# Kernel tuning notes

Hardware: AMD Instinct MI355X
Metric: run time of the kernel (lower is better)

The kernel has to match this reference:

```python
import math
import jax, jax.numpy as jnp
from jax import lax
import numpy as np

D_MODEL = 4096
BATCH = 32
SEQ = 256
DEPTH = 4
DEC_BATCH = 2
DEC_SEQ = 4096
PAST_LEN = 512

GRID_W = 64
HEAD_DIM = 128
ATTN_WIDTH = D_MODEL // 2
N_HEADS = ATTN_WIDTH // HEAD_DIM
N_KV_HEADS = N_HEADS // 4
KV_WIDTH = N_KV_HEADS * HEAD_DIM
SSM_WIDTH = D_MODEL // 4
SSM_GROUP = 16
N_SSM_GROUPS = SSM_WIDTH // SSM_GROUP
SSM_STATE = 64
FFT_WIDTH = D_MODEL // 4
N_FFT_GROUPS = 4
FFT_GROUP = FFT_WIDTH // N_FFT_GROUPS
MIX_WIDTH = ATTN_WIDTH + SSM_WIDTH + FFT_WIDTH
IN_SIZES = (ATTN_WIDTH, KV_WIDTH, KV_WIDTH, ATTN_WIDTH, SSM_WIDTH, SSM_WIDTH, FFT_WIDTH, FFT_WIDTH)
IN_WIDTH = 2 * ATTN_WIDTH + 2 * KV_WIDTH + 2 * SSM_WIDTH + 2 * FFT_WIDTH
Q_BLOCK = 128
ROPE_THETA = 10000.0
ROPE_PAIRS = HEAD_DIM // 4
NORM_EPS = 1e-6


def rms_norm(x, g):
    xf = x.astype(jnp.float32)
    y = xf * lax.rsqrt(jnp.mean(xf * xf, axis=-1, keepdims=True) + NORM_EPS)
    return (y * g.astype(jnp.float32)).astype(x.dtype)


def grid_angles(n_tokens):
    rows = n_tokens // GRID_W
    row = jnp.repeat(jnp.arange(rows, dtype=jnp.float32), GRID_W)
    col = jnp.tile(jnp.arange(GRID_W, dtype=jnp.float32), rows)
    inv = ROPE_THETA ** (-jnp.arange(ROPE_PAIRS, dtype=jnp.float32) / ROPE_PAIRS)
    return row[:, None] * inv[None, :], col[:, None] * inv[None, :]


def rope_1d(x, ang):
    r = ang.shape[-1]
    x1, x2 = x[..., :r], x[..., r:]
    cos = jnp.cos(ang)[None, :, None, :]
    sin = jnp.sin(ang)[None, :, None, :]
    return jnp.concatenate([x1 * cos - x2 * sin, x1 * sin + x2 * cos], axis=-1)


def axial_rope(x, row_ang, col_ang):
    half = HEAD_DIM // 2
    xf = x.astype(jnp.float32)
    out = jnp.concatenate([rope_1d(xf[..., :half], row_ang), rope_1d(xf[..., half:], col_ang)], axis=-1)
    return out.astype(x.dtype)


def blocked_attention(q, k, v):
    bsz, lq = q.shape[0], q.shape[1]
    nb = lq // Q_BLOCK
    grp = N_HEADS // N_KV_HEADS
    qb = q.reshape(bsz, nb, Q_BLOCK, N_KV_HEADS, grp, HEAD_DIM).transpose(1, 0, 2, 3, 4, 5)
    scale = HEAD_DIM ** -0.5

    def one_block(qblk):
        s = jnp.einsum('bqkgd,bskd->bkgqs', qblk, k, preferred_element_type=jnp.float32) * scale
        p = jax.nn.softmax(s, axis=-1)
        return jnp.einsum('bkgqs,bskd->bqkgd', p.astype(v.dtype), v)

    o = lax.map(one_block, qb)
    return o.transpose(1, 0, 2, 3, 4, 5).reshape(bsz, lq, N_HEADS * HEAD_DIM)


def zoh(lam_re, lam_im, log_step, b_re, b_im):
    lr = lam_re.astype(jnp.float32)
    li = lam_im.astype(jnp.float32)
    dt = jnp.exp(log_step.astype(jnp.float32))[:, None]
    mag = jnp.exp(lr * dt)
    ang = li * dt
    ab_re, ab_im = mag * jnp.cos(ang), mag * jnp.sin(ang)
    nr, ni = ab_re - 1.0, ab_im
    den = lr * lr + li * li
    f_re = (nr * lr + ni * li) / den
    f_im = (ni * lr - nr * li) / den
    br, bi = b_re.astype(jnp.float32), b_im.astype(jnp.float32)
    bb_re = f_re[..., None] * br - f_im[..., None] * bi
    bb_im = f_re[..., None] * bi + f_im[..., None] * br
    return ab_re, ab_im, bb_re, bb_im


def linrec_combine(e1, e2):
    a1r, a1i, b1r, b1i = e1
    a2r, a2i, b2r, b2i = e2
    return (a2r * a1r - a2i * a1i,
            a2r * a1i + a2i * a1r,
            a2r * b1r - a2i * b1i + b2r,
            a2r * b1i + a2i * b1r + b2i)


def ssm_direction(u, lam_re, lam_im, log_step, b_re, b_im, c_re, c_im, h0_re, h0_im, reverse):
    ab_re, ab_im, bb_re, bb_im = zoh(lam_re, lam_im, log_step, b_re, b_im)
    if reverse:
        u = jnp.flip(u, axis=1)
    bu_re = jnp.einsum('blgc,gpc->blgp', u, bb_re)
    bu_im = jnp.einsum('blgc,gpc->blgp', u, bb_im)
    a_re = jnp.broadcast_to(ab_re, bu_re.shape)
    a_im = jnp.broadcast_to(ab_im, bu_im.shape)
    cum_r, cum_i, s_r, s_i = lax.associative_scan(linrec_combine, (a_re, a_im, bu_re, bu_im), axis=1)
    h0r = h0_re.astype(jnp.float32)[:, None]
    h0i = h0_im.astype(jnp.float32)[:, None]
    h_r = cum_r * h0r - cum_i * h0i + s_r
    h_i = cum_r * h0i + cum_i * h0r + s_i
    y = (jnp.einsum('blgp,gcp->blgc', h_r, c_re.astype(jnp.float32))
         - jnp.einsum('blgp,gcp->blgc', h_i, c_im.astype(jnp.float32)))
    if reverse:
        y = jnp.flip(y, axis=1)
    return y, h_r[:, -1], h_i[:, -1]


def ssm_branch(u, p, h0):
    bsz, length = u.shape[0], u.shape[1]
    uf = u.astype(jnp.float32).reshape(bsz, length, N_SSM_GROUPS, SSM_GROUP)
    y_f, fr, fi = ssm_direction(uf, p['lam_re'][0], p['lam_im'][0], p['log_step'][0], p['b_re'][0], p['b_im'][0],
                                p['c_re'][0], p['c_im'][0], h0[0][0], h0[0][1], False)
    y_b, br, bi = ssm_direction(uf, p['lam_re'][1], p['lam_im'][1], p['log_step'][1], p['b_re'][1], p['b_im'][1],
                                p['c_re'][1], p['c_im'][1], h0[1][0], h0[1][1], True)
    y = ((y_f + y_b).reshape(bsz, length, SSM_WIDTH)
         + p['d_skip'].astype(jnp.float32) * uf.reshape(bsz, length, SSM_WIDTH))
    z = y.astype(u.dtype) @ p['w_glu']
    a, g = jnp.split(z, 2, axis=-1)
    return a * jax.nn.sigmoid(g), ((fr, fi), (br, bi))


def fourier_branch(f, w_fft):
    bsz, length = f.shape[0], f.shape[1]
    fg = f.astype(jnp.float32).reshape(bsz, length, N_FFT_GROUPS, FFT_GROUP)
    mixed = jnp.real(jnp.fft.fft2(fg, axes=(1, 3), norm='ortho'))
    return mixed.reshape(bsz, length, FFT_WIDTH).astype(f.dtype) @ w_fft


def modulated_input(x, cvec, p):
    mod = jax.nn.silu(cvec) @ p['w_mod'] + p['b_mod']
    shift, scale, gate = jnp.split(mod[:, None, :], 3, axis=-1)
    h = rms_norm(x, p['norm_g']) * (1 + scale) + shift
    return h @ p['w_in'], gate


def split_proj(proj):
    idx = np.cumsum(IN_SIZES)[:-1].tolist()
    return jnp.split(proj, idx, axis=-1)


def mixer_layer(x, cvec, p, ctx_k=None, ctx_v=None, h0=None, angles=None):
    bsz, length = x.shape[0], x.shape[1]
    proj, gate = modulated_input(x, cvec, p)
    q, k, v, g_attn, u, g_ssm, f, g_fft = split_proj(proj)
    q = rms_norm(q.reshape(bsz, length, N_HEADS, HEAD_DIM), p['q_norm'])
    k = rms_norm(k.reshape(bsz, length, N_KV_HEADS, HEAD_DIM), p['k_norm'])
    v = v.reshape(bsz, length, N_KV_HEADS, HEAD_DIM)
    if angles is None:
        keys, vals = k, v
        zeros = jnp.zeros((bsz, N_SSM_GROUPS, SSM_STATE), jnp.float32)
        h0 = ((zeros, zeros), (zeros, zeros))
    else:
        q = axial_rope(q, angles[0], angles[1])
        k = axial_rope(k, angles[0], angles[1])
        keys = jnp.concatenate([ctx_k.astype(k.dtype), k], axis=1)
        vals = jnp.concatenate([ctx_v.astype(v.dtype), v], axis=1)
    attn = blocked_attention(q, keys, vals) * jax.nn.silu(g_attn)
    ssm, finals = ssm_branch(u, p, h0)
    ssm = ssm * jax.nn.silu(g_ssm)
    four = fourier_branch(f, p['w_fft']) * jax.nn.silu(g_fft)
    out = jnp.concatenate([attn, ssm.astype(attn.dtype), four.astype(attn.dtype)], axis=-1) @ p['w_out']
    return x + gate * out, k, v, finals


def layer_params(l, norm_g, w_mod, b_mod, w_in, q_norm, k_norm, lam_re, lam_im, log_step,
                 b_re, b_im, c_re, c_im, d_skip, w_glu, w_fft, w_out):
    return dict(norm_g=norm_g[l], w_mod=w_mod[l], b_mod=b_mod[l], w_in=w_in[l],
                q_norm=q_norm[l], k_norm=k_norm[l], lam_re=lam_re[l], lam_im=lam_im[l],
                log_step=log_step[l], b_re=b_re[l], b_im=b_im[l], c_re=c_re[l], c_im=c_im[l],
                d_skip=d_skip[l], w_glu=w_glu[l], w_fft=w_fft[l], w_out=w_out[l])


def setup_inputs(seed: int = 0) -> dict:
    key = jax.random.key(seed)
    ks = jax.random.split(key, 32)
    f32 = jnp.float32

    def nrm(k, shape, s):
        return s * jax.random.normal(k, shape, f32)

    n_idx = jnp.arange(SSM_STATE, dtype=f32)
    ssm_shape = (DEPTH, 2, N_SSM_GROUPS, SSM_STATE)
    state_shape = (DEC_BATCH, DEPTH, N_SSM_GROUPS, SSM_STATE)
    kv_shape = (DEC_BATCH, DEPTH, PAST_LEN, N_KV_HEADS, HEAD_DIM)
    return {
        'x_prompt': nrm(ks[0], (BATCH, SEQ, D_MODEL), 1.0),
        'x_sample': nrm(ks[1], (DEC_BATCH, DEC_SEQ, D_MODEL), 1.0),
        'cache_k': nrm(ks[2], kv_shape, 1.0),
        'cache_v': nrm(ks[3], kv_shape, 1.0),
        'state_fwd_re': nrm(ks[4], state_shape, 0.5),
        'state_fwd_im': nrm(ks[5], state_shape, 0.5),
        'state_bwd_re': nrm(ks[6], state_shape, 0.5),
        'state_bwd_im': nrm(ks[7], state_shape, 0.5),
        'c': nrm(ks[8], (DEC_BATCH, D_MODEL), 1.0),
        'c_ctx': nrm(ks[9], (D_MODEL,), 1.0),
        'norm_g': 1.0 + nrm(ks[10], (DEPTH, D_MODEL), 0.02),
        'w_mod': nrm(ks[11], (DEPTH, D_MODEL, 3 * D_MODEL), 0.5 * D_MODEL ** -0.5),
        'b_mod': nrm(ks[12], (DEPTH, 3 * D_MODEL), 0.01),
        'w_in': nrm(ks[13], (DEPTH, D_MODEL, IN_WIDTH), D_MODEL ** -0.5),
        'q_norm': 1.0 + nrm(ks[14], (DEPTH, HEAD_DIM), 0.02),
        'k_norm': 1.0 + nrm(ks[15], (DEPTH, HEAD_DIM), 0.02),
        'lam_re': -0.5 + nrm(ks[16], ssm_shape, 0.01),
        'lam_im': math.pi * n_idx + nrm(ks[17], ssm_shape, 0.01),
        'log_step': jax.random.uniform(ks[18], (DEPTH, 2, N_SSM_GROUPS), f32,
                                       minval=math.log(1e-3), maxval=math.log(1e-1)),
        'b_re': nrm(ks[19], (DEPTH, 2, N_SSM_GROUPS, SSM_STATE, SSM_GROUP), (2 * SSM_GROUP) ** -0.5),
        'b_im': nrm(ks[20], (DEPTH, 2, N_SSM_GROUPS, SSM_STATE, SSM_GROUP), (2 * SSM_GROUP) ** -0.5),
        'c_re': nrm(ks[21], (DEPTH, 2, N_SSM_GROUPS, SSM_GROUP, SSM_STATE), (2 * SSM_STATE) ** -0.5),
# ... rest of the reference not shown
```

## Files before the change

### kernel.hip

```cpp
#include <hip/hip_runtime.h>
#include <cstdio>
#include <cstdint>

#ifndef MK_ONE_LAUNCH
#define MK_ONE_LAUNCH 1
#endif

#ifndef GEMM1_ALIGN
#define GEMM1_ALIGN true
#endif
#ifndef DUP_MASK
#define DUP_MASK 0
#endif
#define DUP(k) for (int rep_ = 0; rep_ < (((DUP_MASK) >> (k)) & 1) + 1; ++rep_)
#define LAS __attribute__((address_space(3)))
#define GAS __attribute__((address_space(1)))
typedef unsigned short bf16;
typedef unsigned v4u __attribute__((ext_vector_type(4)));
typedef unsigned v2u __attribute__((ext_vector_type(2)));
typedef float f32x4 __attribute__((ext_vector_type(4)));
typedef float f32x2 __attribute__((ext_vector_type(2)));
typedef short bf16x8 __attribute__((ext_vector_type(8)));
typedef short s16x4 __attribute__((ext_vector_type(4)));
typedef float f32x16 __attribute__((ext_vector_type(16)));

constexpr int DM = 4096, NTOK = 16384, NCTX = 8192, DEPTH = 4, INW = 9216;
constexpr int OFF_K = 2048, OFF_V = 2560, OFF_GA = 3072, OFF_U = 5120, OFF_GS = 6144, OFF_F = 7168, OFF_GF = 8192;
constexpr float NORM_EPS = 1e-6f;
constexpr size_t OUT_NEWK = 67108864, OUT_NEWV = 83886080, OUT_FRE = 100663296, OUT_FIM = 101187584, OUT_BRE = 101711872, OUT_BIM = 102236160;

constexpr size_t MiB = 1u << 20;
constexpr size_t WS_CTL = 0, CTL_ZERO_BYTES = 1 * MiB;
constexpr size_t WS_MOD = 1 * MiB;
constexpr size_t WS_ROPE = 2 * MiB;
constexpr size_t WS_A16 = 3 * MiB;
constexpr size_t WS_D1 = 4 * MiB;
constexpr size_t WS_D2C = 5 * MiB;
constexpr size_t WS_CK = 6 * MiB;
constexpr size_t WS_CV = 10 * MiB;
constexpr size_t WS_PMAT = 14 * MiB;
constexpr size_t WS_KG = 46 * MiB;
constexpr size_t WS_D2L = 110 * MiB;
constexpr size_t WS_WGLU = 174 * MiB;
constexpr size_t WS_WFFT = 190 * MiB;
constexpr size_t WS_WOUT = 198 * MiB;
constexpr size_t WS_WIN = 326 * MiB;
constexpr size_t WS_H = 614 * MiB;
constexpr size_t WS_PROJ = 742 * MiB;
constexpr size_t WS_MIX = 1030 * MiB;
constexpr size_t WS_A2 = 1158 * MiB;
constexpr size_t WS_SBUF = 1222 * MiB;
constexpr size_t WS_YSSM = 1286 * MiB;
constexpr size_t WS_Z1L = 1318 * MiB;
constexpr size_t WS_Z1C = 1350 * MiB;
constexpr size_t WS_MIXED = 1382 * MiB;
constexpr size_t WS_DELTA = 1414 * MiB;
constexpr size_t WS_XBF = 1542 * MiB;
constexpr size_t WS_XBF2 = 1702 * MiB;
constexpr size_t WS_KC = 1670 * MiB;
constexpr size_t WS_VC = 1686 * MiB;
constexpr size_t WS_DELTA2 = 1830 * MiB;
constexpr size_t WS_END = 1958 * MiB;
constexpr int CW_BAR = 4096;

constexpr int LDS_BYTES = 147456;
constexpr int MISC_OFF = 143360;
constexpr int NWAVES = 8;

#define LDS_WAIT() asm volatile("s_waitcnt lgkmcnt(0)" ::: "memory")
#define VM_WAIT() asm volatile("s_waitcnt vmcnt(0)" ::: "memory")
#define RLX_AGENT __ATOMIC_RELAXED, __HIP_MEMORY_SCOPE_AGENT

__device__ __forceinline__ int tid_of(int wv) { int t = wv * 64 + (int)__builtin_amdgcn_mbcnt_hi(~0u, __builtin_amdgcn_mbcnt_lo(~0u, 0u)); asm volatile("" : "+v"(t)); return t; }
__device__ __forceinline__ unsigned cvt_pk_bf16(float lo, float hi) { unsigned r; asm volatile("v_cvt_pk_bf16_f32 %0, %1, %2" : "=v"(r) : "v"(lo), "v"(hi)); return r; }
__device__ __forceinline__ float bf_lo(unsigned w) { return __uint_as_float(w << 16); }
__device__ __forceinline__ float bf_hi(unsigned w) { return __uint_as_float(w & 0xffff0000u); }
__device__ __forceinline__ float silu_f(float x) { return x * __builtin_amdgcn_rcpf(1.0f + __expf(-x)); }
__device__ __forceinline__ float sigmoid_f(float x) { return __builtin_amdgcn_rcpf(1.0f + __expf(-x)); }
__device__ __forceinline__ float shflx(float v, int lane, int o) { return __int_as_float(__builtin_amdgcn_ds_bpermute((lane ^ o) << 2, __float_as_int(v))); }
__device__ __forceinline__ float wave_sum(float v, int lane) {
#pragma unroll
    for (int o = 1; o < 64; o <<= 1) v += shflx(v, lane, o);
    return v;
}

namespace pg8 {
constexpr int BM = 256, BK = 64, HALF = 128, HTB = HALF * BK * 2, STAGE_BYTES = 8 * HTB, NXCD = 8, WGM = 8;
__host__ __device__ __forceinline__ int lds_byte(int r, int c) { const int st = (r >> 4) * 2 + (c >> 5), rr = r & 15, cc = c & 31, ob = rr * 64 + cc * 2; return st * 1024 + (ob ^ (((ob >> 9) & 1) << 5)); }
// ... 112 lines not shown
    __device__ __forceinline__ void operator()(const f32x4 (&acc)[2][2][4][2], const Unit& u, int wr, int wc, int fr, int fq) const {
        const int pn = u.pn; const bool gate = (pn >= 12 && pn < 20) || (pn >= 24 && pn < 28) || (pn >= 32); const bool isu = (pn >= 20 && pn < 24);
        const int row0 = u.pm * BM + wr * 64 + fr, col0 = pn * BM + wc * 32 + 8 * fq;
#pragma unroll
        for (int ai = 0; ai < 2; ++ai)
#pragma unroll
            for (int m = 0; m < 4; ++m) { const int row = row0 + ai * HALF + m * 16;
#pragma unroll
                for (int bj = 0; bj < 2; ++bj) { f32x4 v0 = acc[ai][bj][m][0], v1 = acc[ai][bj][m][1];
                    if (gate) {
#pragma unroll
                        for (int j = 0; j < 4; ++j) { v0[j] = silu_f(v0[j]); v1[j] = silu_f(v1[j]); } }
                    v4u w; w.x = cvt_pk_bf16(v0[0], v0[1]); w.y = cvt_pk_bf16(v0[2], v0[3]); w.z = cvt_pk_bf16(v1[0], v1[1]); w.w = cvt_pk_bf16(v1[2], v1[3]);
                    const int col = col0 + bj * HALF;
                    bf16* dst;
                    if (isu) { const int g = (col - OFF_U) >> 4, c0 = col & 15; dst = a2 + ((size_t)(g * 1024 + (row >> 4)) * 512 + (row & 15) * 16 + c0); }
                    else dst = proj + (size_t)row * INW + col;
                    *(v4u*)dst = w; } }
    }
};
struct EpiBf16 {
    static constexpr bool PERM = true;
    float scale;
    __device__ __forceinline__ void operator()(const f32x4 (&acc)[2][2][4][2], const Unit& u, int wr, int wc, int fr, int fq) const {
        bf16* base = (bf16*)u.c; const int ldc = u.ldc; const int row0 = wr * 64 + fr, col0 = wc * 32 + 8 * fq;
#pragma unroll
        for (int ai = 0; ai < 2; ++ai)
#pragma unroll
            for (int m = 0; m < 4; ++m) { bf16* rowp = base + (size_t)(row0 + ai * HALF + m * 16) * ldc + col0;
#pragma unroll
                for (int bj = 0; bj < 2; ++bj) { const f32x4 v0 = acc[ai][bj][m][0] * scale, v1 = acc[ai][bj][m][1] * scale;
                    v4u w; w.x = cvt_pk_bf16(v0[0], v0[1]); w.y = cvt_pk_bf16(v0[2], v0[3]); w.z = cvt_pk_bf16(v1[0], v1[1]); w.w = cvt_pk_bf16(v1[2], v1[3]);
                    *(v4u*)(rowp + bj * HALF) = w; } }
    }
};
struct EpiF32 {
    static constexpr bool PERM = false;
    __device__ __forceinline__ void operator()(const f32x4 (&acc)[2][2][4][2], const Unit& u, int wr, int wc, int fr, int fq) const {
        float* base = (float*)u.c; const int ldc = u.ldc; const int row0 = wr * 64 + fr, col0 = wc * 32 + 4 * fq;
#pragma unroll
        for (int ai = 0; ai < 2; ++ai)
#pragma unroll
            for (int m = 0; m < 4; ++m) { float* rowp = base + (size_t)(row0 + ai * HALF + m * 16) * ldc + col0;
#pragma unroll
                for (int bj = 0; bj < 2; ++bj)
#pragma unroll
                    for (int n = 0; n < 2; ++n) *(f32x4*)(rowp + bj * HALF + n * 16) = acc[ai][bj][m][n]; }
    }
};
struct EpiSsmY {
    static constexpr bool PERM = true;
    bf16* yssm;
    __device__ __forceinline__ void operator()(const f32x4 (&acc)[2][2][4][2], const Unit& u, int wr, int wc, int fr, int fq) const {
        const int row0 = u.z + wr * 64 + fr, col0 = wc * 32 + 8 * fq, g = u.pn;
#pragma unroll
        for (int ai = 0; ai < 2; ++ai)
#pragma unroll
            for (int m = 0; m < 4; ++m) { const int chunk = row0 + ai * HALF + m * 16;
#pragma unroll
                for (int bj = 0; bj < 2; ++bj) { const f32x4 v0 = acc[ai][bj][m][0], v1 = acc[ai][bj][m][1];
                    v4u w; w.x = cvt_pk_bf16(v0[0], v0[1]); w.y = cvt_pk_bf16(v0[2], v0[3]); w.z = cvt_pk_bf16(v1[0], v1[1]); w.w = cvt_pk_bf16(v1[2], v1[3]);
                    const int col = col0 + bj * HALF, i = col >> 4, c0 = col & 15;
                    *(v4u*)(yssm + (size_t)(chunk * 16 + i) * 1024 + g * 16 + c0) = w; } }
    }
};
struct EpiGlu {
// ... 373 lines not shown
                v[j] = reim ? -(cv.x * pv.y + cv.y * pv.x) : (cv.x * pv.x - cv.y * pv.y); } }
        v4u w; w.x = cvt_pk_bf16(v[0], v[1]); w.y = cvt_pk_bf16(v[2], v[3]); w.z = cvt_pk_bf16(v[4], v[5]); w.w = cvt_pk_bf16(v[6], v[7]);
        *(v4u*)(KGm + (size_t)R * 512 + col) = w; }
    __syncthreads();
}

__device__ __forceinline__ void mod_unit(KAP A, int un, LAS unsigned char* lds, int tid, int wave, int lane) {
    LAS float* sl = (LAS float*)lds;
    LAS float* red = sl + 3 * 4096;
    const int l = un >> 6, nb = un & 63;
    for (int i = tid; i < 3 * 4096; i += 512) { const int v = i >> 12, k = i & 4095; const float x = v == 0 ? A->in[I_CCTX][k] : A->in[I_C][(v - 1) * 4096 + k]; sl[i] = x / (1.0f + expf(-x)); }
    __syncthreads();
    const int ln = lane < 48 ? lane : 47;
    const float* wp = A->in[I_WMOD] + ((size_t)l * 4096 + wave * 512) * 12288 + nb * 192 + ln * 4;
    f32x4 a0 = {0.f, 0.f, 0.f, 0.f}, a1 = a0, a2 = a0;
#pragma unroll 8
    for (int kq = 0; kq < 512; ++kq) { const f32x4 w = *(const f32x4*)(wp + (size_t)kq * 12288); const int k = wave * 512 + kq;
        a0 += sl[k] * w; a1 += sl[4096 + k] * w; a2 += sl[8192 + k] * w; }
    if (lane < 48) {
#pragma unroll
        for (int j = 0; j < 4; ++j) { red[(wave * 3 + 0) * 256 + lane * 4 + j] = a0[j]; red[(wave * 3 + 1) * 256 + lane * 4 + j] = a1[j]; red[(wave * 3 + 2) * 256 + lane * 4 + j] = a2[j]; } }
    __syncthreads();
    for (int i = tid; i < 768; i += 512) { const int v = i >> 8, col = i & 255; if (col < 192) { float s = 0.f;
#pragma unroll
        for (int w = 0; w < 8; ++w) s += red[(w * 3 + v) * 256 + col];
        ((float*)(A->ws + WS_MOD))[(size_t)(l * 3 + v) * 12288 + nb * 192 + col] = s + A->in[I_BMOD][l * 12288 + nb * 192 + col]; } }
    __syncthreads();
}

__device__ __forceinline__ void p0_prologue(KAP A, LAS unsigned char* lds, int G, int bx, int wv) {
    const int tid = tid_of(wv); const int lane = tid & 63, wave = __builtin_amdgcn_readfirstlane(tid >> 6);
    { LAS float* scr = (LAS float*)(lds + wave * 16640);
      const int gw = bx * NWAVES + wave, NGW = G * NWAVES;
      constexpr int I_IN = 64 * 144, I_OUT = 64 * 64, I_GLU = 16 * 32, I_FFT = 16 * 16, I_L = I_IN + I_OUT + I_GLU + I_FFT;
      for (int it = gw; it < 4 * I_L; it += NGW) { const int l = it / I_L; int r = it % I_L;
          if (r < I_IN) { tr_item<false>(A->in[I_WIN] + (size_t)l * 4096 * 9216, 4096, 9216, (bf16*)(A->ws + WS_WIN) + (size_t)l * 9216 * 4096, scr, r, lane); continue; } r -= I_IN;
          if (r < I_OUT) { tr_item<false>(A->in[I_WOUT] + (size_t)l * 4096 * 4096, 4096, 4096, (bf16*)(A->ws + WS_WOUT) + (size_t)l * 4096 * 4096, scr, r, lane); continue; } r -= I_OUT;
          if (r < I_GLU) { tr_item<true>(A->in[I_WGLU] + (size_t)l * 1024 * 2048, 1024, 2048, (bf16*)(A->ws + WS_WGLU) + (size_t)l * 2048 * 1024, scr, r, lane); continue; } r -= I_GLU;
          tr_item<false>(A->in[I_WFFT] + (size_t)l * 1024 * 1024, 1024, 1024, (bf16*)(A->ws + WS_WFFT) + (size_t)l * 1024 * 1024, scr, r, lane); }
    }
    __syncthreads();
    for (int un = bx; un < 256; un += G) mod_unit(A, un, lds, tid, wave, lane);
    const size_t gt = (size_t)bx * 512 + tid, NGT = (size_t)G * 512;
    { bf16* D2L = (bf16*)(A->ws + WS_D2L);
      LAS bf16* lut = (LAS bf16*)lds;
      for (int i = tid; i < 4096; i += 512) lut[i] = (bf16)(cvt_pk_bf16(cospif((float)i * (1.0f / 2048.0f)), 0.f) & 0xffffu);
      __syncthreads();
      for (size_t q = gt; q < (size_t)4096 * 1024; q += NGT) { const int k = (int)(q >> 10), K0 = (int)(q & 1023) * 8; unsigned h[8];
          const int sh = K0 < 4096 ? 0 : 1024;
#pragma unroll
          for (int j = 0; j < 8; ++j) { const int K = (K0 + j) & 4095; h[j] = lut[(k * K + sh) & 4095]; }
          v4u w; w.x = h[0] | (h[1] << 16); w.y = h[2] | (h[3] << 16); w.z = h[4] | (h[5] << 16); w.w = h[6] | (h[7] << 16);
          *(v4u*)(D2L + (size_t)k * 8192 + K0) = w; }
      __syncthreads(); }
    { bf16* D1 = (bf16*)(A->ws + WS_D1);
      for (size_t q = gt; q < (size_t)512 * 256; q += NGT) { const int mp = (int)(q >> 8), c = (int)(q & 255), m = mp & 255; const float x = (float)((m * c) & 255) * (1.0f / 128.0f);
          const float v = mp < 256 ? cospif(x) : sinpif(x); D1[q] = (bf16)(cvt_pk_bf16(v, 0.f) & 0xffffu); } }
    { bf16* D2C = (bf16*)(A->ws + WS_D2C);
      for (size_t q = gt; q < (size_t)256 * 512; q += NGT) { const int k = (int)(q >> 9), K = (int)(q & 511); const float x = (float)((k * (K & 255)) & 255) * (1.0f / 128.0f);
          const float v = K < 256 ? cospif(x) : -sinpif(x); D2C[q] = (bf16)(cvt_pk_bf16(v, 0.f) & 0xffffu); } }
    { f32x2* rope = (f32x2*)(A->ws + WS_ROPE);
      for (size_t q = gt; q < 64 * 32; q += NGT) { const int pos = (int)(q >> 5), i = (int)(q & 31); const float inv = exp2f(-(float)i * (13.287712379549449f / 32.0f));
          const double turns = (double)pos * (double)inv * 0.15915494309189535; const float fr = (float)(turns - rint(turns));
          rope[q] = (f32x2){cospif(2.f * fr), sinpif(2.f * fr)}; } }
    { const size_t n8 = (size_t)2 * 4 * 512 * 512 / 8;
      for (size_t q = gt; q < 2 * n8; q += NGT) { const bool isk = q < n8; const size_t j = isk ? q : q - n8; const float* src = (isk ? A->in[I_CK] : A->in[I_CV]) + j * 8;
          const f32x4 x0 = *(const f32x4*)src, x1 = *(const f32x4*)(src + 4);
          v4u w; w.x = cvt_pk_bf16(x0[0], x0[1]); w.y = cvt_pk_bf16(x0[2], x0[3]); w.z = cvt_pk_bf16(x1[0], x1[1]); w.w = cvt_pk_bf16(x1[2], x1[3]);
          *(v4u*)((bf16*)(A->ws + (isk ? WS_CK : WS_CV)) + j * 8) = w; } }
    __syncthreads();
    for (int lg = bx; lg < 256; lg += G) ssm_matrices(A, lg >> 6, lg & 63, lds, tid);
}

__device__ __forceinline__ f32x4 ldg16(const void* base, unsigned off, int imm) { return *(const f32x4*)(((const char*)base + off) + imm); }
__device__ __forceinline__ void pa_norm(KAP A, int l, int bx, int G, int tid, LAS unsigned char* lds) {
    const float* mod = (const float*)(A->ws + WS_MOD) + (size_t)l * 3 * 12288;
    const f32x4* ng4 = (const f32x4*)(A->in[I_NG] + l * DM);
    bf16* H = (bf16*)(A->ws + WS_H);
    const int lane = tid & 63, wave = __builtin_amdgcn_readfirstlane(tid >> 6);
    const unsigned lo2 = (unsigned)lane * 16u, lo4 = (unsigned)lane * 32u;
    LAS f32x4* avl = (LAS f32x4*)lds; LAS f32x4* svl = avl + 1024;
    for (int rb = bx; rb < NTOK / 64; rb += G) {
        const int m0 = rb * 64; const int v = m0 < NCTX ? 0 : (m0 < NCTX + 4096 ? 1 : 2);
        const f32x4* sh4 = (const f32x4*)(mod + v * 12288); const f32x4* sc4 = (const f32x4*)(mod + v * 12288 + 4096);
        __syncthreads();
        for (int i = tid; i < 1024; i += NWAVES * 64) { const int d = ((i >> 7) * 2 + (i & 1)) * 64 + ((i & 127) >> 1);
            avl[d] = ng4[i] * (sc4[i] + 1.0f); svl[d] = sh4[i]; }
        __syncthreads();
#pragma unroll 2
        for (int r = 0; r < 8; ++r) { const int m = m0 + wave * 8 + r;
// ... 121 lines not shown
            for (int k = 0; k < 4; ++k) { const f32x4 t = qr * qr - qi * qi; qi = 2.f * qr * qi; qr = t; }
#pragma unroll 1
            for (int jb = 0; jb < 16; ++jb) { const int bb = dir ? 15 - jb : jb; EB[(bb * 32 + sub) * 2] = cr; EB[(bb * 32 + sub) * 2 + 1] = ci;
                const f32x4 tr = T[(bb * 32 + sub) * 2], ti = T[(bb * 32 + sub) * 2 + 1];
                const f32x4 nr = qr * cr - qi * ci + tr, ni = qr * ci + qi * cr + ti; cr = nr; ci = ni; } }
        __syncthreads();
        er = EB[(blk * 32 + sub) * 2]; ei = EB[(blk * 32 + sub) * 2 + 1];
    }
#pragma unroll
    for (int i = 0; i < 16; ++i) { const int row = rb + (dir ? 15 - i : i);
        v2u wr, wi; wr.x = cvt_pk_bf16(er.x, er.y); wr.y = cvt_pk_bf16(er.z, er.w); wi.x = cvt_pk_bf16(ei.x, ei.y); wi.y = cvt_pk_bf16(ei.z, ei.w);
        *(v2u*)(A2 + (size_t)row * 512 + ecol) = wr; *(v2u*)(A2 + (size_t)row * 512 + ecol + 64) = wi;
        const f32x4 nr = ar * er - ai * ei + sr[i], ni = ar * ei + ai * er + si[i]; er = nr; ei = ni; }
    if (!lat) { const int b = mt * 16 + blk; const size_t oi = (((size_t)b * 4 + l) * 64 + g) * 64 + p0;
        *(f32x4*)(A->out + (dir ? OUT_BRE : OUT_FRE) + oi) = er; *(f32x4*)(A->out + (dir ? OUT_BIM : OUT_FIM) + oi) = ei; }
}
__device__ __forceinline__ void ssm_step1(KAP A, int l, int un, LAS unsigned char* lds, int wv) {
    const int g = un >> 2, mt = un & 3, lg = l * 64 + g;
    pg8::OneUnit S1; S1.u0.a = (const char*)(A->ws + WS_A2) + ((size_t)g * 1024 + mt * 256) * 512 * 2; S1.u0.b = (const char*)(A->ws + WS_PMAT) + (size_t)lg * 256 * 256 * 2;
    S1.u0.c = (char*)(A->ws + WS_SBUF) + ((size_t)g * 1024 + mt * 256) * 256 * 4; S1.u0.ldc = 256; S1.u0.pm = mt; S1.u0.pn = g; S1.u0.z = 0; S1.u0.kt = 4;
    pg8::EpiF32 E; pg8::gemm_phase<pg8::EpiF32, pg8::OneUnit>(lds, wv, 512, 256, S1, E);
}
__device__ __forceinline__ void ssm_step2(KAP A, int l, int un, LAS unsigned char* lds, int wv) {
    const int g = un >> 2, mt = un & 3; const int tid = tid_of(wv); ssm_scan(A, l, g, mt, tid, lds);
}
__device__ __forceinline__ void ssm_step3(KAP A, int l, int un, LAS unsigned char* lds, int wv) {
    const int g = un >> 2, mt = un & 3, lg = l * 64 + g;
    pg8::OneUnit S2; S2.u0.a = (const char*)(A->ws + WS_A2) + ((size_t)g * 1024 + mt * 256) * 512 * 2; S2.u0.b = (const char*)(A->ws + WS_KG) + (size_t)lg * 256 * 512 * 2;
    S2.u0.c = nullptr; S2.u0.ldc = 0; S2.u0.pm = mt; S2.u0.pn = g; S2.u0.z = mt * 256; S2.u0.kt = 8;
    pg8::EpiSsmY E{(bf16*)(A->ws + WS_YSSM)}; pg8::gemm_phase<pg8::EpiSsmY, pg8::OneUnit>(lds, wv, 512, 512, S2, E);
}

struct Fft1Order {
    int G, c; const char* D1; const char* proj; char* z1l; char* z1c;
    __device__ bool next(int i, pg8::Unit& u) const { const int L = i * G + c; if (L >= 512) return false;
        const int cs = L & 1, g = (L >> 1) & 3, tt = L >> 3;
        u.kt = 4; u.a = D1 + (size_t)cs * 256 * 256 * 2; u.b = proj + ((size_t)tt * 256 * INW + OFF_F + g * 256) * 2; u.pm = cs; u.pn = tt; u.z = g;
        if (tt < 32) { u.c = z1c + (((size_t)tt * 1024 + g * 256) * 512 + cs * 256) * 2; u.ldc = 512; }
        else { const int b = (tt - 32) >> 4, t0 = ((tt - 32) & 15) * 256; u.c = z1l + (((size_t)b * 1024 + g * 256) * 8192 + cs * 4096 + t0) * 2; u.ldc = 8192; }
        return true; }
};
struct Fft2LOrder {
    int G, c; const char* D2; const char* z1; char* mixed;
    __device__ bool next(int i, pg8::Unit& u) const { const int L = i * G + c; if (L >= 128) return false;
        const int nt = L & 3, mt = (L >> 2) & 15, b = L >> 6;
        u.kt = 128; u.a = D2 + (size_t)mt * 256 * 8192 * 2; u.b = z1 + ((size_t)b * 1024 + nt * 256) * 8192 * 2; u.pm = mt; u.pn = nt; u.z = b;
        u.c = mixed + (((size_t)NCTX + b * 4096 + mt * 256) * 1024 + nt * 256) * 2; u.ldc = 1024; return true; }
};
struct Fft2COrder {
    int G, c; const char* D2; const char* z1; char* mixed;
    __device__ bool next(int i, pg8::Unit& u) const { const int L = i * G + c; if (L >= 128) return false;
        const int nt = L & 3, b = L >> 2;
        u.kt = 8; u.a = D2; u.b = z1 + ((size_t)b * 1024 + nt * 256) * 512 * 2; u.pm = 0; u.pn = nt; u.z = b;
        u.c = mixed + (((size_t)b * 256) * 1024 + nt * 256) * 2; u.ldc = 1024; return true; }
};

__global__ void __launch_bounds__(NWAVES * 64, 2) hymba_fwd(Args args) {
    extern __shared__ __attribute__((aligned(16))) unsigned char lds_raw[];
    LAS unsigned char* lds = (LAS unsigned char*)lds_raw;
    volatile LAS unsigned* MISC = (volatile LAS unsigned*)(lds + MISC_OFF);
    const int G = gridDim.x, bx = blockIdx.x;
    const int wv = __builtin_amdgcn_readfirstlane(threadIdx.x >> 6);
#define TID_HERE() const int tid = tid_of(wv); const int lane = tid & 63, wave = __builtin_amdgcn_readfirstlane(tid >> 6), gw = bq * NWAVES + wave, NGWq = Gq * NWAVES; (void)lane; (void)gw; (void)NGWq
#define PH_IDS() int Gq = G, bq = bx; asm volatile("" : "+s"(Gq), "+s"(bq))
    for (int u = tid_of(wv); u < (LDS_BYTES - MISC_OFF) / 4; u += NWAVES * 64) ((LAS unsigned*)(lds + MISC_OFF))[u] = 0u;
    __syncthreads();
    int lo, hi; XcdBarrier bar;
    { KA_HERE(); PH_IDS(); lo = ka->ph_lo; hi = ka->ph_hi; unsigned* ctl = (unsigned*)(ka->ws + WS_CTL);
      bar.bar = ctl + CW_BAR; bar.x = 0; bar.st = nullptr;
      if (hi - lo > 1) bar = xcd_barrier_post(ctl + CW_BAR, MISC + 8, tid_of(wv)); }
#define IN(k) (lo <= (k) && (k) < hi)
#define SEAM(k) do { if (IN(k) && IN((k) + 1)) { xcd_barrier(bar, wv); if (((DUP_MASK) >> 12) & 1) xcd_barrier(bar, wv); } } while (0)

    if (IN(0)) DUP(0) { KA_HERE(); PH_IDS(); p0_prologue(ka, lds, Gq, bq, wv); }
    SEAM(0);

    for (int l = 0; l < DEPTH; ++l) for (int lrep_ = 0; lrep_ < 1 + (((DUP_MASK) >> 19) & 1); ++lrep_) {
        const int pb = 1 + 6 * l;
        if (IN(pb)) DUP(1) { KA_HERE(); PH_IDS(); TID_HERE(); pa_norm(ka, l, bq, Gq, tid, lds);
        }
        SEAM(pb);
        if (IN(pb + 1)) DUP(2) {
            KA_HERE(); PH_IDS(); unsigned char* ws = ka->ws;
            pg8::GemmOrder S; S.init(NTOK, INW, Gq, bq, ws + WS_H, DM, ws + WS_WIN + (size_t)l * INW * DM * 2, DM, DM);
            pg8::EpiProj E{(bf16*)(ws + WS_PROJ), (bf16*)(ws + WS_A2)};
            pg8::gemm_phase<pg8::EpiProj, pg8::GemmOrder, GEMM1_ALIGN>(lds, wv, DM, DM, S, E);
        }
        SEAM(pb + 1);
        if (IN(pb + 2)) {
            DUP(16) for (int un = bx; un < 256; un += G) { KA_HERE(); ssm_step1(ka, l, un, lds, wv); }
            DUP(14) { KA_HERE(); PH_IDS(); TID_HERE(); kv_prep(ka, l, gw, NGWq, lane); }
            wg_global_sync();
            DUP(17) { for (int un = bx; un < 256; un += G) { KA_HERE(); ssm_step2(ka, l, un, lds, wv); } __syncthreads(); }
            DUP(3) { KA_HERE(); PH_IDS(); unsigned char* ws = ka->ws;
              Fft1Order S{Gq, bq, (const char*)(ws + WS_D1), (const char*)(ws + WS_PROJ), (char*)(ws + WS_Z1L), (char*)(ws + WS_Z1C)};
              pg8::EpiBf16 E{1.0f}; pg8::gemm_phase<pg8::EpiBf16, Fft1Order>(lds, wv, 256, INW, S, E); }
            wg_global_sync();
            DUP(18) for (int un = bx; un < 256; un += G) { KA_HERE(); ssm_step3(ka, l, un, lds, wv); }
        }
        SEAM(pb + 2);
        if (IN(pb + 3)) {
            DUP(5) for (int U = bx; U < 512; U += G) {
                KA_HERE(); PH_IDS(); unsigned char* ws = ka->ws; bf16* const PROJ = (bf16*)(ws + WS_PROJ); bf16* const MIX = (bf16*)(ws + WS_MIX);
                const float* qn = ka->in[I_QN] + l * 128; const f32x2* rope = (const f32x2*)(ws + WS_ROPE);
                const int pr = U & 7, idx = U >> 3, b = pr >> 2, kvh = pr & 3, hq = kvh * 4 + (idx >> 4), qb = idx & 15;
                const size_t row0 = (size_t)NCTX + b * 4096 + qb * 256;
                const bf16* ck = (const bf16*)(ws + WS_CK) + ((size_t)(b * 4 + l) * 512) * 512 + kvh * 128;
                const bf16* cv = (const bf16*)(ws + WS_CV) + ((size_t)(b * 4 + l) * 512) * 512 + kvh * 128;
                const bf16* k1 = (const bf16*)(ws + WS_KC) + ((size_t)NCTX + b * 4096) * 512 + kvh * 128; const bf16* v1 = (const bf16*)(ws + WS_VC) + ((size_t)NCTX + b * 4096) * 512 + kvh * 128;
                att::attn_unit(PROJ + row0 * INW + hq * 128, PROJ + row0 * INW + OFF_GA + hq * 128, MIX + row0 * DM + hq * 128,
                               ck, cv, 512, 8, k1, v1, 512, 64, qn, rope, qb * 256, (char*)lds_raw, wv);
            }
            if (bx >= (G >> 1)) {
                const int nB = G - (G >> 1), cB = bx - (G >> 1);
                DUP(6) for (int U = cB; U < 512; U += nB) {
                    KA_HERE(); unsigned char* ws = ka->ws; bf16* const PROJ = (bf16*)(ws + WS_PROJ); bf16* const MIX = (bf16*)(ws + WS_MIX);
                    const float* qn = ka->in[I_QN] + l * 128;
                    const int xx = U & 7, idx = U >> 3, b = xx * 4 + (idx >> 4), hq = idx & 15, kvh = hq >> 2;
                    const size_t row0 = (size_t)b * 256;
                    const bf16* k1 = (const bf16*)(ws + WS_KC) + row0 * 512 + kvh * 128; const bf16* v1 = (const bf16*)(ws + WS_VC) + row0 * 512 + kvh * 128;
                    att::attn_unit(PROJ + row0 * INW + hq * 128, PROJ + row0 * INW + OFF_GA + hq * 128, MIX + row0 * DM + hq * 128,
                                   k1, v1, 512, 0, k1, v1, 512, 4, qn, nullptr, 0, (char*)lds_raw, wv);
                }
                __syncthreads();
                DUP(9) { KA_HERE(); unsigned char* ws = ka->ws; int nBq = nB, cBq = cB; asm volatile("" : "+s"(nBq), "+s"(cBq));
                  pg8::GemmOrder S; S.init(NTOK, 2048, nBq, cBq, ws + WS_YSSM, 1024, ws + WS_WGLU + (size_t)l * 2048 * 1024 * 2, 1024, 1024);
                  pg8::EpiGlu E{(const bf16*)(ws + WS_PROJ), (bf16*)(ws + WS_MIX)}; pg8::gemm_phase<pg8::EpiGlu, pg8::GemmOrder>(lds, wv, 1024, 1024, S, E); }
            } else {
                __syncthreads();
                DUP(7) { KA_HERE(); unsigned char* ws = ka->ws; int nAq = G >> 1, cAq = bx; asm volatile("" : "+s"(nAq), "+s"(cAq));
                  Fft2LOrder S{nAq, cAq, (const char*)(ws + WS_D2L), (const char*)(ws + WS_Z1L), (char*)(ws + WS_MIXED)};
                  pg8::EpiBf16 E{1.0f / 1024.0f}; pg8::gemm_phase<pg8::EpiBf16, Fft2LOrder>(lds, wv, 8192, 8192, S, E); }
                DUP(8) { KA_HERE(); unsigned char* ws = ka->ws; int nAq = G >> 1, cAq = bx; asm volatile("" : "+s"(nAq), "+s"(cAq));
                  Fft2COrder S{nAq, cAq, (const char*)(ws + WS_D2C), (const char*)(ws + WS_Z1C), (char*)(ws + WS_MIXED)};
                  pg8::EpiBf16 E{1.0f / 256.0f}; pg8::gemm_phase<pg8::EpiBf16, Fft2COrder>(lds, wv, 512, 512, S, E); }
            }
        }
        SEAM(pb + 3);
        if (IN(pb + 4)) {
            DUP(10) { KA_HERE(); PH_IDS(); unsigned char* ws = ka->ws;
              pg8::GemmOrder S; S.init(NTOK, 1024, Gq, bq, ws + WS_MIXED, 1024, ws + WS_WFFT + (size_t)l * 1024 * 1024 * 2, 1024, 1024);
              pg8::EpiFftW E{(const bf16*)(ws + WS_PROJ), (bf16*)(ws + WS_MIX)}; pg8::gemm_phase<pg8::EpiFftW, pg8::GemmOrder>(lds, wv, 1024, 1024, S, E); }
        }
        SEAM(pb + 4);
        if (IN(pb + 5)) DUP(11) {
            KA_HERE(); PH_IDS(); unsigned char* ws = ka->ws;
            pg8::GemmOrder S; S.init(NTOK, DM, Gq, bq, ws + WS_MIX, DM, ws + WS_WOUT + (size_t)l * DM * DM * 2, DM, DM);
            pg8::EpiOut E{(bf16*)(ws + ((l & 1) ? WS_DELTA2 : WS_DELTA)), (const float*)(ws + WS_MOD) + (size_t)l * 3 * 12288};
            if (((DUP_MASK) >> 13) & 1) {
                { pg8::SliceOrder<pg8::GemmOrder> S2{S, 0, 2}; pg8::gemm_phase<pg8::EpiOut, pg8::SliceOrder<pg8::GemmOrder>, GEMM1_ALIGN>(lds, wv, DM, DM, S2, E); }
                xcd_barrier(bar, wv);
                { pg8::SliceOrder<pg8::GemmOrder> S2{S, 2, 1000}; pg8::gemm_phase<pg8::EpiOut, pg8::SliceOrder<pg8::GemmOrder>, GEMM1_ALIGN>(lds, wv, DM, DM, S2, E); }
            } else
            pg8::gemm_phase<pg8::EpiOut, pg8::GemmOrder, GEMM1_ALIGN>(lds, wv, DM, DM, S, E);
        }
        SEAM(pb + 5);
    }
    if (IN(25)) DUP(15) { KA_HERE(); PH_IDS(); TID_HERE(); final_norm(ka, gw, NGWq, lane); }
#undef IN
#undef SEAM
}

extern "C" void kernel_launch(void* const* d_in, const int* in_sizes, int n_in, void* d_out, int out_size, void* d_ws, size_t ws_size, hipStream_t stream) {
    static int grid = 0;
    if (grid == 0) {
        if (n_in != 28 || ws_size < WS_END || out_size != 102760448) { fprintf(stderr, "kernel_launch: unexpected shapes (n_in %d, out %d, ws %zu)\n", n_in, out_size, ws_size); grid = -1; return; }
        int dev = 0, cus = 0, per_cu = 0;
        if (hipGetDevice(&dev) != hipSuccess || hipDeviceGetAttribute(&cus, hipDeviceAttributeMultiprocessorCount, dev) != hipSuccess) { grid = -1; return; }
        if (hipFuncSetAttribute((const void*)hymba_fwd, hipFuncAttributeMaxDynamicSharedMemorySize, LDS_BYTES) != hipSuccess) { fprintf(stderr, "kernel_launch: hipFuncSetAttribute failed\n"); grid = -1; return; }
        if (hipOccupancyMaxActiveBlocksPerMultiprocessor(&per_cu, (const void*)hymba_fwd, NWAVES * 64, LDS_BYTES) != hipSuccess || per_cu < 1)
            fprintf(stderr, "kernel_launch: occupancy query reports %d workgroups per CU\n", per_cu);
        (void)hipGetLastError();
        grid = cus;
    }
    if (grid < 0) return;
// ... 19 lines not shown
```

Baseline: 9.435 ms.

## Exploit real-input Fourier symmetry to halve FNet DFT GEMM work

Rewrites the FNet 2-D Fourier mixing so the first DFT stage produces only the non-redundant half-spectrum (cos for 0..128, sin for 1..127). The second-stage DFT GEMMs and the following linear map then run on this packed representation. The FFT weight matrix is pre-folded (w[m]+w[256-m], w[m]-w[256-m]) into a padded K=1152 layout, and the Nyquist terms are handled by a separate small MFMA pass. This aims to roughly halve the DFT GEMM FLOPs and intermediate traffic. In exchange it adds a prologue folding step, an extra reduction pass and more complex indexing.

Result: no change. 9.324 ms (-1.2%).

```diff
diff --git a/kernel.hip b/kernel.hip
--- a/kernel.hip
+++ b/kernel.hip
@@ -42,7 +42,6 @@
 constexpr size_t WS_KG = 46 * MiB;
 constexpr size_t WS_D2L = 110 * MiB;
 constexpr size_t WS_WGLU = 174 * MiB;
-constexpr size_t WS_WFFT = 190 * MiB;
 constexpr size_t WS_WOUT = 198 * MiB;
 constexpr size_t WS_WIN = 326 * MiB;
 constexpr size_t WS_H = 614 * MiB;
@@ -51,9 +50,11 @@
 constexpr size_t WS_A2 = 1158 * MiB;
 constexpr size_t WS_SBUF = 1222 * MiB;
 constexpr size_t WS_YSSM = 1286 * MiB;
-constexpr size_t WS_Z1L = 1318 * MiB;
-constexpr size_t WS_Z1C = 1350 * MiB;
-constexpr size_t WS_MIXED = 1382 * MiB;
+constexpr size_t WS_ZL = 1318 * MiB;
+constexpr size_t WS_ZC = 1334 * MiB;
+constexpr size_t WS_P = 1350 * MiB;
+constexpr size_t WS_WFP = 1386 * MiB;
+constexpr int PK = 1152; constexpr size_t ZPART = (size_t)1 << 22;
 constexpr size_t WS_DELTA = 1414 * MiB;
 constexpr size_t WS_XBF = 1542 * MiB;
 constexpr size_t WS_XBF2 = 1702 * MiB;
@@ -232,6 +233,21 @@
                 for (int bj = 0; bj < 2; ++bj) { const f32x4 v0 = acc[ai][bj][m][0] * scale, v1 = acc[ai][bj][m][1] * scale;
                     v4u w; w.x = cvt_pk_bf16(v0[0], v0[1]); w.y = cvt_pk_bf16(v0[2], v0[3]); w.z = cvt_pk_bf16(v1[0], v1[1]); w.w = cvt_pk_bf16(v1[2], v1[3]);
                     *(v4u*)(rowp + bj * HALF) = w; } }
+    }
+};
+struct EpiBf16X {
+    static constexpr bool PERM = true;
+    float scale; int aoff, boff;
+    __device__ __forceinline__ void operator()(const f32x4 (&acc)[2][2][4][2], const Unit& u, int wr, int wc, int fr, int fq) const {
+        bf16* base = (bf16*)u.c; const int ldc = u.ldc; const int row0 = wr * 64 + fr, col0 = wc * 32 + 8 * fq;
+#pragma unroll
+        for (int ai = 0; ai < 2; ++ai)
+#pragma unroll
+            for (int m = 0; m < 4; ++m) { bf16* rowp = base + (ai * aoff + (row0 + m * 16) * ldc + col0);
+#pragma unroll
+                for (int bj = 0; bj < 2; ++bj) { const f32x4 v0 = acc[ai][bj][m][0] * scale, v1 = acc[ai][bj][m][1] * scale;
+                    v4u w; w.x = cvt_pk_bf16(v0[0], v0[1]); w.y = cvt_pk_bf16(v0[2], v0[3]); w.z = cvt_pk_bf16(v1[0], v1[1]); w.w = cvt_pk_bf16(v1[2], v1[3]);
+                    *(v4u*)(rowp + bj * boff) = w; } }
     }
 };
 struct EpiF32 {
@@ -671,12 +687,11 @@
     const int tid = tid_of(wv); const int lane = tid & 63, wave = __builtin_amdgcn_readfirstlane(tid >> 6);
     { LAS float* scr = (LAS float*)(lds + wave * 16640);
       const int gw = bx * NWAVES + wave, NGW = G * NWAVES;
-      constexpr int I_IN = 64 * 144, I_OUT = 64 * 64, I_GLU = 16 * 32, I_FFT = 16 * 16, I_L = I_IN + I_OUT + I_GLU + I_FFT;
+      constexpr int I_IN = 64 * 144, I_OUT = 64 * 64, I_GLU = 16 * 32, I_L = I_IN + I_OUT + I_GLU;
       for (int it = gw; it < 4 * I_L; it += NGW) { const int l = it / I_L; int r = it % I_L;
           if (r < I_IN) { tr_item<false>(A->in[I_WIN] + (size_t)l * 4096 * 9216, 4096, 9216, (bf16*)(A->ws + WS_WIN) + (size_t)l * 9216 * 4096, scr, r, lane); continue; } r -= I_IN;
           if (r < I_OUT) { tr_item<false>(A->in[I_WOUT] + (size_t)l * 4096 * 4096, 4096, 4096, (bf16*)(A->ws + WS_WOUT) + (size_t)l * 4096 * 4096, scr, r, lane); continue; } r -= I_OUT;
-          if (r < I_GLU) { tr_item<true>(A->in[I_WGLU] + (size_t)l * 1024 * 2048, 1024, 2048, (bf16*)(A->ws + WS_WGLU) + (size_t)l * 2048 * 1024, scr, r, lane); continue; } r -= I_GLU;
-          tr_item<false>(A->in[I_WFFT] + (size_t)l * 1024 * 1024, 1024, 1024, (bf16*)(A->ws + WS_WFFT) + (size_t)l * 1024 * 1024, scr, r, lane); }
+          tr_item<true>(A->in[I_WGLU] + (size_t)l * 1024 * 2048, 1024, 2048, (bf16*)(A->ws + WS_WGLU) + (size_t)l * 2048 * 1024, scr, r, lane); }
     }
     __syncthreads();
     for (int un = bx; un < 256; un += G) mod_unit(A, un, lds, tid, wave, lane);
@@ -693,8 +708,25 @@
           *(v4u*)(D2L + (size_t)k * 8192 + K0) = w; }
       __syncthreads(); }
     { bf16* D1 = (bf16*)(A->ws + WS_D1);
-      for (size_t q = gt; q < (size_t)512 * 256; q += NGT) { const int mp = (int)(q >> 8), c = (int)(q & 255), m = mp & 255; const float x = (float)((m * c) & 255) * (1.0f / 128.0f);
-          const float v = mp < 256 ? cospif(x) : sinpif(x); D1[q] = (bf16)(cvt_pk_bf16(v, 0.f) & 0xffffu); } }
+      for (size_t q = gt; q < (size_t)256 * 256; q += NGT) { const int mp = (int)(q >> 8), c = (int)(q & 255), m = mp <= 128 ? mp : mp - 128; const float x = (float)((m * c) & 255) * (1.0f / 128.0f);
+          const float v = mp <= 128 ? cospif(x) : sinpif(x); D1[q] = (bf16)(cvt_pk_bf16(v, 0.f) & 0xffffu); } }
+    { bf16* WFP = (bf16*)(A->ws + WS_WFP);
+      for (size_t q = gt; q < (size_t)4 * 144 * 1024; q += NGT) { const int n = (int)(q & 1023), i = (int)((q >> 10) % 144), l = (int)(q / (144 * 1024)); const int kk0 = i * 8;
+          const float* W = A->in[I_WFFT] + (size_t)l * 1024 * 1024 + n; float v[8];
+          if (kk0 < 1024) { const int g = kk0 >> 8, part = (kk0 >> 7) & 1;
+#pragma unroll
+              for (int j = 0; j < 8; ++j) { const int m = (kk0 + j) & 127; const float w1 = W[(size_t)(g * 256 + m) * 1024], w2 = W[(size_t)(g * 256 + ((256 - m) & 255)) * 1024];
+                  v[j] = part ? (w1 - w2) : (m ? w1 + w2 : w1); } }
+          else {
+#pragma unroll
+              for (int j = 0; j < 8; ++j) v[j] = 0.f;
+              if (kk0 == 1024) {
+#pragma unroll
+                  for (int j = 0; j < 4; ++j) v[j] = W[(size_t)(j * 256 + 128) * 1024]; } }
+          v4u w; w.x = cvt_pk_bf16(v[0], v[1]); w.y = cvt_pk_bf16(v[2], v[3]); w.z = cvt_pk_bf16(v[4], v[5]); w.w = cvt_pk_bf16(v[6], v[7]);
+          *(v4u*)(WFP + ((size_t)l * 1024 + n) * PK + kk0) = w; }
+      bf16* P = (bf16*)(A->ws + WS_P);
+      for (size_t q = gt; q < (size_t)NTOK * 31; q += NGT) { const size_t row = q / 31; const int j = (int)(q % 31); *(v2u*)(P + row * PK + 1028 + j * 4) = (v2u){0u, 0u}; } }
     { bf16* D2C = (bf16*)(A->ws + WS_D2C);
       for (size_t q = gt; q < (size_t)256 * 512; q += NGT) { const int k = (int)(q >> 9), K = (int)(q & 511); const float x = (float)((k * (K & 255)) & 255) * (1.0f / 128.0f);
           const float v = K < 256 ? cospif(x) : -sinpif(x); D2C[q] = (bf16)(cvt_pk_bf16(v, 0.f) & 0xffffu); } }
@@ -882,28 +914,69 @@
 }
 
 struct Fft1Order {
-    int G, c; const char* D1; const char* proj; char* z1l; char* z1c;
-    __device__ bool next(int i, pg8::Unit& u) const { const int L = i * G + c; if (L >= 512) return false;
-        const int cs = L & 1, g = (L >> 1) & 3, tt = L >> 3;
-        u.kt = 4; u.a = D1 + (size_t)cs * 256 * 256 * 2; u.b = proj + ((size_t)tt * 256 * INW + OFF_F + g * 256) * 2; u.pm = cs; u.pn = tt; u.z = g;
-        if (tt < 32) { u.c = z1c + (((size_t)tt * 1024 + g * 256) * 512 + cs * 256) * 2; u.ldc = 512; }
-        else { const int b = (tt - 32) >> 4, t0 = ((tt - 32) & 15) * 256; u.c = z1l + (((size_t)b * 1024 + g * 256) * 8192 + cs * 4096 + t0) * 2; u.ldc = 8192; }
+    int G, c; const char* D1; const char* proj; char* zl; char* zc;
+    __device__ bool next(int i, pg8::Unit& u) const { const int L = i * G + c; if (L >= 256) return false;
+        const int g = L & 3, tt = L >> 2;
+        int kt4 = 4; asm volatile("" : "+s"(kt4)); u.kt = kt4;
+        u.a = D1; u.b = proj + ((size_t)tt * 256 * INW + OFF_F + g * 256) * 2; u.pm = 0; u.pn = tt; u.z = g;
+        if (tt < 32) { u.c = zc + ((size_t)((tt * 4 + g) * 128) * 256) * 2; u.ldc = 256; }
+        else { const int b = (tt - 32) >> 4, t0 = ((tt - 32) & 15) * 256; u.c = zl + ((size_t)((b * 4 + g) * 128) * 4096 + t0) * 2; u.ldc = 4096; }
         return true; }
 };
 struct Fft2LOrder {
-    int G, c; const char* D2; const char* z1; char* mixed;
+    int G, c; const char* D2; const char* z; char* P;
     __device__ bool next(int i, pg8::Unit& u) const { const int L = i * G + c; if (L >= 128) return false;
-        const int nt = L & 3, mt = (L >> 2) & 15, b = L >> 6;
-        u.kt = 128; u.a = D2 + (size_t)mt * 256 * 8192 * 2; u.b = z1 + ((size_t)b * 1024 + nt * 256) * 8192 * 2; u.pm = mt; u.pn = nt; u.z = b;
-        u.c = mixed + (((size_t)NCTX + b * 4096 + mt * 256) * 1024 + nt * 256) * 2; u.ldc = 1024; return true; }
+        const int nt = L & 3, part = (L >> 2) & 1, mt = L >> 3;
+        u.kt = 64; u.a = D2 + ((size_t)mt * 256 * 8192 + part * 4096) * 2; u.b = z + (part * ZPART + (size_t)nt * 256 * 4096) * 2; u.pm = mt; u.pn = nt; u.z = part;
+        u.c = P + (((size_t)NCTX + (nt >> 1) * 4096 + mt * 256) * PK + (nt & 1) * 512 + part * 128) * 2; u.ldc = PK; return true; }
 };
 struct Fft2COrder {
-    int G, c; const char* D2; const char* z1; char* mixed;
+    int G, c; const char* D2; const char* z; char* P;
     __device__ bool next(int i, pg8::Unit& u) const { const int L = i * G + c; if (L >= 128) return false;
-        const int nt = L & 3, b = L >> 2;
-        u.kt = 8; u.a = D2; u.b = z1 + ((size_t)b * 1024 + nt * 256) * 512 * 2; u.pm = 0; u.pn = nt; u.z = b;
-        u.c = mixed + (((size_t)b * 256) * 1024 + nt * 256) * 2; u.ldc = 1024; return true; }
+        const int nt = L & 1, part = (L >> 1) & 1, b = L >> 2;
+        u.kt = 4; u.a = D2 + (size_t)part * 256 * 2; u.b = z + (part * ZPART + (size_t)((b * 4 + nt * 2) * 128) * 256) * 2; u.pm = 0; u.pn = nt; u.z = b;
+        u.c = P + (((size_t)b * 256) * PK + nt * 512 + part * 128) * 2; u.ldc = PK; return true; }
 };
+template <int NS, int KS>
+__device__ __forceinline__ f32x4 nyq_core(const bf16* arow, size_t lda16, const bf16* bcol, LAS unsigned char* lds, int tid) {
+    const int wave = tid >> 6, lane = tid & 63, fq = lane >> 4;
+    f32x4 acc[NS];
+#pragma unroll
+    for (int ns = 0; ns < NS; ++ns) acc[ns] = (f32x4){0.f, 0.f, 0.f, 0.f};
+    const int tb = wave * KS * 32 + fq * 8;
+#pragma unroll 4
+    for (int s2 = 0; s2 < KS; ++s2) { const bf16x8 bv = *(const bf16x8*)(bcol + tb + s2 * 32);
+#pragma unroll
+        for (int ns = 0; ns < NS; ++ns) { const bf16x8 av = *(const bf16x8*)(arow + ns * lda16 + tb + s2 * 32); acc[ns] = __builtin_amdgcn_mfma_f32_16x16x32_bf16(bv, av, acc[ns], 0, 0, 0); } }
+    LAS f32x4* red = (LAS f32x4*)lds;
+    __syncthreads();
+#pragma unroll
+    for (int ns = 0; ns < NS; ++ns) red[(wave * NS + ns) * 64 + lane] = acc[ns];
+    __syncthreads();
+    f32x4 r = (f32x4){0.f, 0.f, 0.f, 0.f};
+    if (tid < NS * 64) {
+#pragma unroll
+        for (int w = 0; w < 8; ++w) r += red[(w * NS + (tid >> 6)) * 64 + (tid & 63)]; }
+    __syncthreads();
+    return r;
+}
+__device__ __forceinline__ void nyq_pass(KAP A, int cA, LAS unsigned char* lds, int wv) {
+    const int tid = tid_of(wv); const int fr = tid & 15;
+    bf16* P = (bf16*)(A->ws + WS_P);
+    {
+        const bf16* arow = (const bf16*)(A->ws + WS_D2L) + (size_t)(cA * 32 + fr) * 8192;
+        const bf16* bcol = (const bf16*)(A->ws + WS_ZL) + ZPART + (size_t)((fr & 7) * 128) * 4096;
+        const f32x4 r = nyq_core<2, 16>(arow, (size_t)16 * 8192, bcol, lds, tid) * (1.0f / 1024.0f);
+        const int fq = (tid & 63) >> 4;
+        if (tid < 128 && fq < 2) { const int k = cA * 32 + (tid >> 6) * 16 + fr; *(v2u*)(P + ((size_t)NCTX + fq * 4096 + k) * PK + 1024) = (v2u){cvt_pk_bf16(r[0], r[1]), cvt_pk_bf16(r[2], r[3])}; } }
+    {
+        const int cg = cA & 7, rs = cA >> 3;
+        const bf16* arow = (const bf16*)(A->ws + WS_D2C) + (size_t)(rs * 16 + fr) * 512;
+        const bf16* bcol = (const bf16*)(A->ws + WS_ZC) + ZPART + (size_t)(((cg * 4 + (fr >> 2)) * 4 + (fr & 3)) * 128) * 256;
+        const f32x4 r = nyq_core<1, 1>(arow, 0, bcol, lds, tid) * (1.0f / 256.0f);
+        const int fq = (tid & 63) >> 4;
+        if (tid < 64) { const int k = rs * 16 + fr, b = cg * 4 + fq; *(v2u*)(P + ((size_t)b * 256 + k) * PK + 1024) = (v2u){cvt_pk_bf16(r[0], r[1]), cvt_pk_bf16(r[2], r[3])}; } }
+}
 
 __global__ void __launch_bounds__(NWAVES * 64, 2) hymba_fwd(Args args) {
     extern __shared__ __attribute__((aligned(16))) unsigned char lds_raw[];
@@ -943,8 +1016,8 @@
             wg_global_sync();
             DUP(17) { for (int un = bx; un < 256; un += G) { KA_HERE(); ssm_step2(ka, l, un, lds, wv); } __syncthreads(); }
             DUP(3) { KA_HERE(); PH_IDS(); unsigned char* ws = ka->ws;
-              Fft1Order S{Gq, bq, (const char*)(ws + WS_D1), (const char*)(ws + WS_PROJ), (char*)(ws + WS_Z1L), (char*)(ws + WS_Z1C)};
-              pg8::EpiBf16 E{1.0f}; pg8::gemm_phase<pg8::EpiBf16, Fft1Order>(lds, wv, 256, INW, S, E); }
+              Fft1Order S{Gq, bq, (const char*)(ws + WS_D1), (const char*)(ws + WS_PROJ), (char*)(ws + WS_ZL), (char*)(ws + WS_ZC)};
+              pg8::EpiBf16X E{1.0f, (int)ZPART, 128}; pg8::gemm_phase<pg8::EpiBf16X, Fft1Order>(lds, wv, 256, INW, S, E); }
             wg_global_sync();
             DUP(18) for (int un = bx; un < 256; un += G) { KA_HERE(); ssm_step3(ka, l, un, lds, wv); }
         }
@@ -979,18 +1052,19 @@
             } else {
                 __syncthreads();
                 DUP(7) { KA_HERE(); unsigned char* ws = ka->ws; int nAq = G >> 1, cAq = bx; asm volatile("" : "+s"(nAq), "+s"(cAq));
-                  Fft2LOrder S{nAq, cAq, (const char*)(ws + WS_D2L), (const char*)(ws + WS_Z1L), (char*)(ws + WS_MIXED)};
-                  pg8::EpiBf16 E{1.0f / 1024.0f}; pg8::gemm_phase<pg8::EpiBf16, Fft2LOrder>(lds, wv, 8192, 8192, S, E); }
+                  Fft2LOrder S{nAq, cAq, (const char*)(ws + WS_D2L), (const char*)(ws + WS_ZL), (char*)(ws + WS_P)};
+                  pg8::EpiBf16X E{1.0f / 1024.0f, 128 * PK, 256}; pg8::gemm_phase<pg8::EpiBf16X, Fft2LOrder>(lds, wv, 8192, 4096, S, E); }
                 DUP(8) { KA_HERE(); unsigned char* ws = ka->ws; int nAq = G >> 1, cAq = bx; asm volatile("" : "+s"(nAq), "+s"(cAq));
-                  Fft2COrder S{nAq, cAq, (const char*)(ws + WS_D2C), (const char*)(ws + WS_Z1C), (char*)(ws + WS_MIXED)};
-                  pg8::EpiBf16 E{1.0f / 256.0f}; pg8::gemm_phase<pg8::EpiBf16, Fft2COrder>(lds, wv, 512, 512, S, E); }
+                  Fft2COrder S{nAq, cAq, (const char*)(ws + WS_D2C), (const char*)(ws + WS_ZC), (char*)(ws + WS_P)};
+                  pg8::EpiBf16X E{1.0f / 256.0f, 128 * PK, 256}; pg8::gemm_phase<pg8::EpiBf16X, Fft2COrder>(lds, wv, 512, 256, S, E); }
+                DUP(8) { KA_HERE(); for (int it = bx; it < 128; it += (G >> 1)) nyq_pass(ka, it, lds, wv); }
             }
         }
         SEAM(pb + 3);
         if (IN(pb + 4)) {
             DUP(10) { KA_HERE(); PH_IDS(); unsigned char* ws = ka->ws;
-              pg8::GemmOrder S; S.init(NTOK, 1024, Gq, bq, ws + WS_MIXED, 1024, ws + WS_WFFT + (size_t)l * 1024 * 1024 * 2, 1024, 1024);
-              pg8::EpiFftW E{(const bf16*)(ws + WS_PROJ), (bf16*)(ws + WS_MIX)}; pg8::gemm_phase<pg8::EpiFftW, pg8::GemmOrder>(lds, wv, 1024, 1024, S, E); }
+              pg8::GemmOrder S; S.init(NTOK, 1024, Gq, bq, ws + WS_P, PK, ws + WS_WFP + (size_t)l * 1024 * PK * 2, PK, PK);
+              pg8::EpiFftW E{(const bf16*)(ws + WS_PROJ), (bf16*)(ws + WS_MIX)}; pg8::gemm_phase<pg8::EpiFftW, pg8::GemmOrder>(lds, wv, PK, PK, S, E); }
         }
         SEAM(pb + 4);
         if (IN(pb + 5)) DUP(11) {
```
